# Performance work log

Hardware: AMD Instinct MI355X
Metric: run time of the kernel (lower is better)

The kernel has to match this reference:

```python
"""Hybrid YOCO-style autoregressive decoder trunk (DEPTH layers, all mixers causal).

Layers 0 .. DEPTH//2-1 (mixer A): gated short convolution y = W_out(B * conv3(C * (W_in x))).
Layers DEPTH//2 .. DEPTH-1 (mixer B): native sparse attention with compressed-block,
selected-block (top-n, gathered) and sliding-window branches, merged by sigmoid gates.
All key/value-side quantities of mixer B (three K/V pairs, compressed block keys/values)
are computed ONCE from the residual stream after the last mixer-A layer and shared by
every mixer-B layer; each B layer owns its query / gate projection and output projection.
Every layer: half-step SwiGLU FFN, token mixer, half-step SwiGLU FFN (macaron); every
sub-layer is wrapped in sandwich RMSNorm and adaLN shift/scale/gate from c.
Positions: ALiBi linear penalties (no rotation) in all attention branches.

Inputs: x (BATCH, SEQ, D_MODEL), c (BATCH, D_MODEL), weights from setup_inputs().
Output: (BATCH, SEQ, D_MODEL).
"""
import jax
import jax.numpy as jnp
from jax import lax

D_MODEL = 1024
BATCH = 8
SEQ = 4096
DEPTH = 4

N_HEADS = 16
HEAD_DIM = D_MODEL // N_HEADS
N_KV_GROUPS = 4
HEADS_PER_GROUP = N_HEADS // N_KV_GROUPS
N_BRANCH = 3
CMP_LEN = 32
CMP_STRIDE = 16
CMP_HIDDEN = 4 * HEAD_DIM
SLC_LEN = 64
SLC_TOP_N = 16
WINDOW = 512
Q_BLOCK = 64
D_FF = 2816
CONV_WIDTH = 3
RMS_EPS = 1e-6
NEG_INF = -1e30
FORCE_SCORE = 1e30


def rms_norm(x, g):
    x32 = x.astype(jnp.float32)
    y = x32 * lax.rsqrt(jnp.mean(x32 * x32, axis=-1, keepdims=True) + RMS_EPS)
    return (y * g.astype(jnp.float32)).astype(x.dtype)


def masked_softmax(s, mask):
    s = jnp.where(mask, s, NEG_INF)
    m = jnp.max(s, axis=-1, keepdims=True)
    e = jnp.where(mask, jnp.exp(s - m), 0.0)
    return e / jnp.maximum(jnp.sum(e, axis=-1, keepdims=True), 1e-30)


def alibi_slopes():
    h = jnp.arange(1, N_HEADS + 1, dtype=jnp.float32)
    return jnp.exp2(-8.0 * h / N_HEADS).reshape(N_KV_GROUPS, HEADS_PER_GROUP)


def modulate_pre(x, g_pre, shift, scale):
    return rms_norm(x, g_pre) * (1.0 + scale[:, None, :]) + shift[:, None, :]


def gated_post_add(x, y, g_post, gate, weight):
    return x + weight * gate[:, None, :] * rms_norm(y, g_post)


def swiglu_ffn(h, w_in, w_out):
    g, u = jnp.split(h @ w_in, 2, axis=-1)
    return (jax.nn.silu(g) * u) @ w_out


def causal_shift(v, n):
    if n == 0:
        return v
    return jnp.pad(v[:, :-n], ((0, 0), (n, 0), (0, 0)))


def short_conv_mixer(h, w_in, conv_w, w_out):
    b_gate, c_gate, u = jnp.split(h @ w_in, 3, axis=-1)
    v = c_gate * u
    y = sum(conv_w[k] * causal_shift(v, CONV_WIDTH - 1 - k) for k in range(CONV_WIDTH))
    return (b_gate * y) @ w_out


def build_shared_kv(x, c, kv_norm_g, kv_ada_w, kv_ada_b, kv_w, cmp_pos, cmp_w1, cmp_w2):
    '''K/V side of every NSA branch, computed once from the residual stream x.'''
    B, S, _ = x.shape
    G, dh = N_KV_GROUPS, HEAD_DIM
    shift, scale = jnp.split(jax.nn.silu(c) @ kv_ada_w + kv_ada_b, 2, axis=-1)
    h = modulate_pre(x, kv_norm_g, shift, scale)
    kv = (h @ kv_w).reshape(B, S, N_BRANCH, 2, G, dh)
    kv = jnp.transpose(kv, (2, 3, 0, 4, 1, 5))
    n_cmp = (S - CMP_LEN) // CMP_STRIDE + 1
    tok = jnp.arange(n_cmp)[:, None] * CMP_STRIDE + jnp.arange(CMP_LEN)[None, :]
    blocks = kv[0][:, :, :, tok] + cmp_pos[:, None, None, None]
    blocks = blocks.reshape(2, B, G, n_cmp, CMP_LEN * dh)
    hid = jax.nn.gelu(jnp.einsum('kbgnf,kfh->kbgnh', blocks, cmp_w1))
    kv_cmp = jnp.einsum('kbgnh,khd->kbgnd', hid, cmp_w2)
    kv_slc = kv[1].reshape(2, B, G, S // SLC_LEN, SLC_LEN, dh)
    kv_win = jnp.pad(kv[2], ((0, 0), (0, 0), (0, 0), (WINDOW, 0), (0, 0)))
    return kv_cmp, kv_slc, kv_win


def nsa_mixer(h, kv_cmp, kv_slc, kv_win, w_in, w_out):
    B, S, _ = h.shape
    G, R, dh = N_KV_GROUPS, HEADS_PER_GROUP, HEAD_DIM
    f32 = jnp.float32
    proj = h @ w_in
    q = proj[..., :N_HEADS * dh].reshape(B, S, G, R, dh) * (dh ** -0.5)
    gates = jax.nn.sigmoid(proj[..., N_HEADS * dh:].astype(f32)).reshape(B, S, N_BRANCH, G, R)
    k_cmp, v_cmp = kv_cmp[0], kv_cmp[1]
    k_slc, v_slc = kv_slc[0], kv_slc[1]
    k_win, v_win = kv_win[0], kv_win[1]
    n_cmp = k_cmp.shape[2]
    n_slc = k_slc.shape[2]
    top_n = min(SLC_TOP_N, n_slc)
    cmp_start = jnp.arange(n_cmp) * CMP_STRIDE
    cmp_end = cmp_start + CMP_LEN - 1
    slc_start = jnp.arange(n_slc) * SLC_LEN
    overlap = ((cmp_start[:, None] < slc_start[None, :] + SLC_LEN)
               & (cmp_end[:, None] >= slc_start[None, :])).astype(f32)
    slopes = alibi_slopes()
    sl5 = slopes[None, :, :, None, None]
    bi = jnp.arange(B)[:, None, None, None]
    gi = jnp.arange(G)[None, :, None, None]
    blk = jnp.arange(n_slc)

    def attend_block(qi):
        q0 = qi * Q_BLOCK
        qb = lax.dynamic_slice_in_dim(q, q0, Q_BLOCK, axis=1)
        t = q0 + jnp.arange(Q_BLOCK)
        d_cmp = t[:, None] - cmp_end[None, :]
        s = jnp.einsum('bqgrd,bgnd->bgrqn', qb, k_cmp, preferred_element_type=f32)
        s = s - sl5 * d_cmp.astype(f32)
        p_cmp = masked_softmax(s, d_cmp >= 0)
        o_cmp = jnp.einsum('bgrqn,bgnd->bqgrd', p_cmp.astype(v_cmp.dtype), v_cmp)
        imp = jnp.einsum('bgrqn,nj->bgqj', p_cmp, overlap)
        cur = t // SLC_LEN
        forced = (blk[None, :] == 0) | (blk[None, :] == cur[:, None]) | (blk[None, :] == cur[:, None] - 1)
        future = slc_start[None, :] > t[:, None]
        imp = jnp.where(forced, FORCE_SCORE, jnp.where(future, NEG_INF, imp))
        _, idx = lax.top_k(imp, top_n)
        k_sel = k_slc[bi, gi, idx]
        v_sel = v_slc[bi, gi, idx]
        d_sel = t[None, None, :, None, None] - (idx[..., None] * SLC_LEN + jnp.arange(SLC_LEN))
        s = jnp.einsum('bqgrd,bgqnld->bgrqnl', qb, k_sel, preferred_element_type=f32)
        s = s - slopes[None, :, :, None, None, None] * d_sel[:, :, None].astype(f32)
        s = s.reshape(B, G, R, Q_BLOCK, top_n * SLC_LEN)
        m_sel = (d_sel >= 0)[:, :, None].reshape(B, G, 1, Q_BLOCK, top_n * SLC_LEN)
        p_sel = masked_softmax(s, m_sel).reshape(B, G, R, Q_BLOCK, top_n, SLC_LEN)
        o_sel = jnp.einsum('bgrqnl,bgqnld->bqgrd', p_sel.astype(v_sel.dtype), v_sel)
        kw = lax.dynamic_slice_in_dim(k_win, q0, WINDOW + Q_BLOCK, axis=2)
        vw = lax.dynamic_slice_in_dim(v_win, q0, WINDOW + Q_BLOCK, axis=2)
        spos = q0 - WINDOW + jnp.arange(WINDOW + Q_BLOCK)
        d_win = t[:, None] - spos[None, :]
        m_win = (d_win >= 0) & (d_win < WINDOW) & (spos[None, :] >= 0)
        s = jnp.einsum('bqgrd,bgkd->bgrqk', qb, kw, preferred_element_type=f32)
        s = s - sl5 * d_win.astype(f32)
        p_win = masked_softmax(s, m_win)
        o_win = jnp.einsum('bgrqk,bgkd->bqgrd', p_win.astype(vw.dtype), vw)
        g = lax.dynamic_slice_in_dim(gates, q0, Q_BLOCK, axis=1)
        o = (g[:, :, 0, :, :, None] * o_cmp.astype(f32)
             + g[:, :, 1, :, :, None] * o_sel.astype(f32)
             + g[:, :, 2, :, :, None] * o_win.astype(f32))
        return o.astype(h.dtype)

    o = lax.map(attend_block, jnp.arange(S // Q_BLOCK))
    o = jnp.moveaxis(o, 0, 1).reshape(B, S, N_HEADS * dh)
    return o @ w_out


def setup_inputs(seed: int = 0) -> dict:
    key = jax.random.key(seed)
    ks = jax.random.split(key, 20)
    f32 = jnp.float32
    D = D_MODEL
    n_a = DEPTH // 2
    n_b = DEPTH - n_a
    kv_cols = N_BRANCH * 2 * N_KV_GROUPS * HEAD_DIM

    def dense(k, shape, fan_in):
        return jax.random.normal(k, shape, f32) * fan_in ** -0.5

    def small(k, shape, s):
        return jax.random.normal(k, shape, f32) * s

    return {
        "x": jax.random.normal(ks[0], (BATCH, SEQ, D), f32),
        "c": jax.random.normal(ks[1], (BATCH, D), f32),
        "ada_w": dense(ks[2], (DEPTH, D, 9 * D), D),
        "ada_b": small(ks[3], (DEPTH, 9 * D), 0.01),
        "norm_g": 1.0 + small(ks[4], (DEPTH, 3, 2, D), 0.05),
        "ffn_w_in": dense(ks[5], (DEPTH, 2, D, 2 * D_FF), D),
        "ffn_w_out": dense(ks[6], (DEPTH, 2, D_FF, D), D_FF),
        "a_w_in": dense(ks[7], (n_a, D, 3 * D), D),
        "a_conv": dense(ks[8], (n_a, CONV_WIDTH, D), CONV_WIDTH),
        "a_w_out": dense(ks[9], (n_a, D, D), D),
        "kv_norm_g": 1.0 + small(ks[10], (D,), 0.05),
        "kv_ada_w": dense(ks[11], (D, 2 * D), D),
        "kv_ada_b": small(ks[12], (2 * D,), 0.01),
        "kv_w": dense(ks[13], (D, kv_cols), D),
        "cmp_pos": small(ks[14], (2, CMP_LEN, HEAD_DIM), 0.1),
        "cmp_w1": dense(ks[15], (2, CMP_LEN * HEAD_DIM, CMP_HIDDEN), CMP_LEN * HEAD_DIM),
        "cmp_w2": dense(ks[16], (2, CMP_HIDDEN, HEAD_DIM), CMP_HIDDEN),
        "b_w_in": dense(ks[17], (n_b, D, N_HEADS * HEAD_DIM + N_BRANCH * N_HEADS), D),
        "b_w_out": dense(ks[18], (n_b, N_HEADS * HEAD_DIM, D), N_HEADS * HEAD_DIM),
    }


def reference(x, c, ada_w, ada_b, norm_g, ffn_w_in, ffn_w_out, a_w_in, a_conv, a_w_out,
              kv_norm_g, kv_ada_w, kv_ada_b, kv_w, cmp_pos, cmp_w1, cmp_w2, b_w_in, b_w_out):
    B = x.shape[0]
    D = x.shape[-1]
    n_a = DEPTH // 2
    kv_cmp = kv_slc = kv_win = None
    for layer in range(DEPTH):
        if layer == n_a:
            kv_cmp, kv_slc, kv_win = build_shared_kv(
                x, c, kv_norm_g, kv_ada_w, kv_ada_b, kv_w, cmp_pos, cmp_w1, cmp_w2)
        mod = (jax.nn.silu(c) @ ada_w[layer] + ada_b[layer]).reshape(B, 3, 3, D)
        g = norm_g[layer]
        h = modulate_pre(x, g[0, 0], mod[:, 0, 0], mod[:, 0, 1])
        y = swiglu_ffn(h, ffn_w_in[layer, 0], ffn_w_out[layer, 0])
        x = gated_post_add(x, y, g[0, 1], mod[:, 0, 2], 0.5)
        h = modulate_pre(x, g[1, 0], mod[:, 1, 0], mod[:, 1, 1])
        if layer < n_a:
            y = short_conv_mixer(h, a_w_in[layer], a_conv[layer], a_w_out[layer])
        else:
            y = nsa_mixer(h, kv_cmp, kv_slc, kv_win, b_w_in[layer - n_a], b_w_out[layer - n_a])
        x = gated_post_add(x, y, g[1, 1], mod[:, 1, 2], 1.0)
        h = modulate_pre(x, g[2, 0], mod[:, 2, 0], mod[:, 2, 1])
        y = swiglu_ffn(h, ffn_w_in[layer, 1], ffn_w_out[layer, 1])
        x = gated_post_add(x, y, g[2, 1], mod[:, 2, 2], 0.5)
    return x
```

## Files before the change

kernel.hip:

```cpp
#include <hip/hip_runtime.h>
#include <hip/hip_cooperative_groups.h>
#include <cstdio>
#include <cstdint>
namespace cg = cooperative_groups;
namespace pg8 {
#define PG8_LAS __attribute__((address_space(3)))
typedef unsigned short bf16_t;
typedef short bf16x8 __attribute__((ext_vector_type(8)));
typedef float f32x4 __attribute__((ext_vector_type(4)));
typedef unsigned u32x4 __attribute__((ext_vector_type(4)));
constexpr int BM = 256, BK = 64, HALF = 128, HTB = HALF * BK * 2  , STAGE_BYTES = 8 * HTB, NXCD = 8, WGM = 8;

__host__ __device__ __forceinline__ int lds_byte(int r, int c) { const int st = (r >> 4) * 2 + (c >> 5), rr = r & 15, cc = c & 31, ob = rr * 64 + cc * 2; return st * 1024 + (ob ^ (((ob >> 9) & 1) << 5)); }
__host__ __device__ __forceinline__ void stage_rc(int b, int& R, int& C) { const int st = b / 1024, sb = b % 1024, swz = sb ^ (((sb >> 9) & 1) << 5); R = (st >> 1) * 16 + swz / 64; C = (st & 1) * 32 + (swz % 64) / 2; }
__host__ __device__ __forceinline__ int perm32(int rho) { const int n = rho >> 4, i = rho & 15; return 8 * (i >> 2) + 4 * n + (i & 3); }

struct Unit { int pm, pn; };
struct Gemm { const bf16_t* A; const bf16_t* Bt; int M, N, K, lda; };

struct StaticOrder {
    int nM, nN, nwg, G, c;
    __host__ __device__ void init(int M, int N, int G_, int c_) { nM = M / BM; nN = N / BM; nwg = nM * nN; G = G_; c = c_; }
    __host__ __device__ bool next(int i, Unit& u) const {
        const long L = (long)i * G + c; if (L >= nwg) return false;
// ... 123 lines not shown
    }
    PG8_WAIT_V(0);
    if constexpr (!ALIGN_EPI) { if (wr == 0) PG8_BAR; }
    PG8_BAR;
    if constexpr (Epi::AFTER_DRAIN) { E.fused(acc, cur, wr, wc, fr, fq, lds, wid, lane); S.done(cur); }
#undef PG8_SA
#undef PG8_SB
#undef PG8_STAGE
#undef PG8_LDA
#undef PG8_LDB
#undef PG8_MMA
#undef PG8_WAIT_V
#undef PG8_WAIT_L
#undef PG8_BAR
#undef PG8_SCHED
}
}
#define LAS __attribute__((address_space(3)))
using pg8::bf16_t; using pg8::bf16x8; using pg8::f32x4; using pg8::u32x4; using pg8::cvt_pk_bf16;
typedef float f32x16 __attribute__((ext_vector_type(16)));
typedef int i32x4 __attribute__((ext_vector_type(4)));
typedef unsigned u32x2 __attribute__((ext_vector_type(2)));
typedef float f32x2 __attribute__((ext_vector_type(2)));

constexpr int T = 32768, D = 1024, FF = 2816, SEQ = 4096, NBATCH = 8;
constexpr int NPH = 45;
constexpr float EPS = 1e-6f, LOG2E = 1.4426950408889634f;
constexpr size_t MiB = 1u << 20;
constexpr size_t WS_FIN = 0;
constexpr size_t WS_FOUT = WS_FIN + 88 * MiB;
constexpr size_t WS_AIN = WS_FOUT + 44 * MiB;
constexpr size_t WS_AOUT = WS_AIN + 12 * MiB;
constexpr size_t WS_KVW = WS_AOUT + 4 * MiB;
constexpr size_t WS_CW1 = WS_KVW + 3 * MiB;
constexpr size_t WS_BIN = WS_CW1 + 2 * MiB;
constexpr size_t WS_BOUT = WS_BIN + 5 * MiB;
constexpr size_t WS_MOD = WS_BOUT + 4 * MiB;
constexpr size_t WS_KVMOD = WS_MOD + 4ull * 8 * 9216 * 4;
constexpr size_t WS_CBIAS = WS_KVMOD + 8ull * 2048 * 4;
constexpr size_t WS_H = WS_MOD + 2 * MiB;
constexpr size_t WS_HID = WS_H + 64 * MiB;
constexpr size_t WS_Y = WS_HID + 176 * MiB;
constexpr size_t WS_PART = WS_Y + 64 * MiB;
constexpr size_t WS_GATES = WS_PART + 2 * MiB;
constexpr size_t WS_KC = WS_GATES + 6 * MiB;
constexpr size_t WS_KS = WS_KC + 33 * MiB;
constexpr size_t WS_KW = WS_KS + 16 * MiB;
constexpr size_t WS_VST = WS_KW + 16 * MiB;
constexpr size_t WS_VWT = WS_VST + 16 * MiB;
constexpr size_t WS_HIDC = WS_VWT + 16 * MiB;
constexpr size_t WS_KCMP = WS_HIDC + 8 * MiB;
constexpr size_t WS_VCMPT = WS_KCMP + 1 * MiB;
constexpr size_t WS_BAR = WS_VCMPT + 1 * MiB;
constexpr size_t WS_END = WS_BAR + 1 * MiB;
constexpr int LDS_BYTES = 135168;

struct Params { const float* in[19]; float* out; unsigned char* ws; int ph_lo, ph_hi; };
enum { I_X = 0, I_C, I_ADAW, I_ADAB, I_NORMG, I_FIN, I_FOUT, I_AIN, I_ACONV, I_AOUT, I_KVNG, I_KVADAW, I_KVADAB, I_KVW, I_CPOS, I_CW1, I_CW2, I_BIN, I_BOUT };

__device__ __forceinline__ float bf2f(unsigned short b) { return __uint_as_float((unsigned)b << 16); }
__device__ __forceinline__ float fexp2(float x) { return __builtin_amdgcn_exp2f(x); }
__device__ __forceinline__ float frcp(float x) { return __builtin_amdgcn_rcpf(x); }
__device__ __forceinline__ float silu_f(float g) { return g * frcp(1.f + fexp2(-g * LOG2E)); }
__device__ __forceinline__ float wave_sum(float v) {
#pragma unroll
    for (int o = 1; o < 64; o <<= 1) v += __shfl_xor(v, o);
    return v;
}
template <class Tp> __device__ __forceinline__ Tp* uptr(Tp* p) { const unsigned long long v = (unsigned long long)p; const unsigned lo = __builtin_amdgcn_readfirstlane((unsigned)v), hi = __builtin_amdgcn_readfirstlane((unsigned)(v >> 32)); typedef __attribute__((address_space(1))) Tp* gptr_t; gptr_t gp = (gptr_t)(((unsigned long long)hi << 32) | lo); return (Tp*)gp; }
#define LDS_WAIT() asm volatile("s_waitcnt lgkmcnt(0)" ::: "memory")

namespace pg8 {
__device__ __forceinline__ u32x4 pack8(const f32x4 a, const f32x4 b) { u32x4 w; w.x = cvt_pk_bf16(a[0], a[1]); w.y = cvt_pk_bf16(a[2], a[3]); w.z = cvt_pk_bf16(b[0], b[1]); w.w = cvt_pk_bf16(b[2], b[3]); return w; }
struct EpiSwiglu {
    static constexpr bool PERM = true, AFTER_DRAIN = false;
    bf16_t* O;
    __device__ __forceinline__ void operator()(const f32x4 (&acc)[2][2][4][2], const Unit& u, int wr, int wc, int fr, int fq) const {
        const int row0 = u.pm * BM + wr * 64 + fr, col0 = u.pn * 128 + wc * 32 + 8 * fq;
#pragma unroll
        for (int ai = 0; ai < 2; ++ai)
#pragma unroll
            for (int m = 0; m < 4; ++m) {
                f32x4 h0, h1;
#pragma unroll
                for (int e = 0; e < 4; ++e) { h0[e] = silu_f(acc[ai][0][m][0][e]) * acc[ai][1][m][0][e]; h1[e] = silu_f(acc[ai][0][m][1][e]) * acc[ai][1][m][1][e]; }
                *(u32x4*)(O + (size_t)(row0 + ai * HALF + m * 16) * FF + col0) = pack8(h0, h1);
            }
    }
};
struct EpiY {
    static constexpr bool PERM = true, AFTER_DRAIN = false;
    bf16_t* Y; float* part;
    __device__ __forceinline__ void operator()(const f32x4 (&acc)[2][2][4][2], const Unit& u, int wr, int wc, int fr, int fq) const {
        const int row0 = u.pm * BM + wr * 64 + fr, col0 = u.pn * BM + wc * 32 + 8 * fq;
#pragma unroll
        for (int ai = 0; ai < 2; ++ai)
#pragma unroll
            for (int m = 0; m < 4; ++m) {
                const int row = row0 + ai * HALF + m * 16; float ss = 0.f;
#pragma unroll
                for (int bj = 0; bj < 2; ++bj) {
                    const f32x4 a = acc[ai][bj][m][0], b = acc[ai][bj][m][1];
                    ss += (a[0] * a[0] + a[1] * a[1]) + (a[2] * a[2] + a[3] * a[3]) + (b[0] * b[0] + b[1] * b[1]) + (b[2] * b[2] + b[3] * b[3]);
                    *(u32x4*)(Y + (size_t)row * D + col0 + bj * HALF) = pack8(a, b);
                }
                ss += __shfl_xor(ss, 16); ss += __shfl_xor(ss, 32);
                if (fq == 0) part[(size_t)row * 16 + u.pn * 4 + wc] = ss;
            }
    }
};
struct EpiConvIn {
    static constexpr bool PERM = true, AFTER_DRAIN = false;
    bf16_t* V; bf16_t* Bg;
    __device__ __forceinline__ void operator()(const f32x4 (&acc)[2][2][4][2], const Unit& u, int wr, int wc, int fr, int fq) const {
        const int row0 = u.pm * BM + wr * 64 + fr;
        if (u.pn < 8) {
            const int col0 = u.pn * 128 + wc * 32 + 8 * fq;
#pragma unroll
            for (int ai = 0; ai < 2; ++ai)
#pragma unroll
                for (int m = 0; m < 4; ++m)
                    *(u32x4*)(V + (size_t)(row0 + ai * HALF + m * 16) * D + col0) = pack8(acc[ai][0][m][0] * acc[ai][1][m][0], acc[ai][0][m][1] * acc[ai][1][m][1]);
        } else {
            const int col0 = (u.pn - 8) * BM + wc * 32 + 8 * fq;
#pragma unroll
            for (int ai = 0; ai < 2; ++ai)
#pragma unroll
                for (int m = 0; m < 4; ++m)
#pragma unroll
                    for (int bj = 0; bj < 2; ++bj)
                        *(u32x4*)(Bg + (size_t)(row0 + ai * HALF + m * 16) * D + col0 + bj * HALF) = pack8(acc[ai][bj][m][0], acc[ai][bj][m][1]);
        }
    }
};
struct EpiQG {
    static constexpr bool PERM = true, AFTER_DRAIN = false;
    bf16_t* Q; float* G;
    __device__ __forceinline__ void operator()(const f32x4 (&acc)[2][2][4][2], const Unit& u, int wr, int wc, int fr, int fq) const {
        const int row0 = u.pm * BM + wr * 64 + fr;
        if (u.pn < 4) {
            const int col0 = u.pn * BM + wc * 32 + 8 * fq; const float sc = 0.125f * LOG2E;
#pragma unroll
            for (int ai = 0; ai < 2; ++ai)
#pragma unroll
                for (int m = 0; m < 4; ++m)
#pragma unroll
                    for (int bj = 0; bj < 2; ++bj)
                        *(u32x4*)(Q + (size_t)(row0 + ai * HALF + m * 16) * D + col0 + bj * HALF) = pack8(acc[ai][bj][m][0] * sc, acc[ai][bj][m][1] * sc);
        } else {
            const int col0 = wc * 32 + 8 * fq;
            if (col0 < 48) {
#pragma unroll
                for (int ai = 0; ai < 2; ++ai)
#pragma unroll
                    for (int m = 0; m < 4; ++m) {
                        float* gp = G + (size_t)(row0 + ai * HALF + m * 16) * 48 + col0;
#pragma unroll
                        for (int n = 0; n < 2; ++n) { f32x4 s;
#pragma unroll
                            for (int e = 0; e < 4; ++e) s[e] = frcp(1.f + fexp2(-acc[ai][0][m][n][e] * LOG2E));
                            *(f32x4*)(gp + 4 * n) = s; }
                    }
            }
        }
    }
};
struct EpiKV {
    static constexpr bool PERM = true, AFTER_DRAIN = false;
    bf16_t *KC, *KS, *KW, *VSt, *VWt;
    __device__ __forceinline__ void operator()(const f32x4 (&acc)[2][2][4][2], const Unit& u, int wr, int wc, int fr, int fq) const {
        const int br = u.pn >> 1, kv = u.pn & 1;
        const int row0 = u.pm * BM + wr * 64 + fr, b = row0 >> 12;
        const int d0 = (wc & 1) * 32 + 8 * fq;
        if (br == 0 || kv == 0) {
            bf16_t* base = br == 0 ? KC + (size_t)kv * 32 * 4096 * 64 : (br == 1 ? KS : KW);
#pragma unroll
            for (int ai = 0; ai < 2; ++ai)
#pragma unroll
                for (int m = 0; m < 4; ++m)
#pragma unroll
                    for (int bj = 0; bj < 2; ++bj) {
                        const int s = (row0 + ai * HALF + m * 16) & 4095, g = 2 * bj + (wc >> 1);
                        *(u32x4*)(base + ((size_t)(b * 4 + g) * 4096 + s) * 64 + d0) = pack8(acc[ai][bj][m][0], acc[ai][bj][m][1]);
                    }
        } else {
            bf16_t* base = br == 1 ? VSt : VWt;
#pragma unroll
            for (int ai = 0; ai < 2; ++ai)
#pragma unroll
                for (int m = 0; m < 4; ++m)
#pragma unroll
                    for (int bj = 0; bj < 2; ++bj) {
                        const int s = (row0 + ai * HALF + m * 16) & 4095, g = 2 * bj + (wc >> 1);
                        bf16_t* p = base + (((size_t)(b * 4 + g) * 64 + (s >> 6)) * 64 + d0) * 64 + (s & 63);
                        const u32x4 w = pack8(acc[ai][bj][m][0], acc[ai][bj][m][1]);
                        p[0 * 64] = (bf16_t)(w.x & 0xffffu); p[1 * 64] = (bf16_t)(w.x >> 16); p[2 * 64] = (bf16_t)(w.y & 0xffffu); p[3 * 64] = (bf16_t)(w.y >> 16);
                        p[4 * 64] = (bf16_t)(w.z & 0xffffu); p[5 * 64] = (bf16_t)(w.z >> 16); p[6 * 64] = (bf16_t)(w.w & 0xffffu); p[7 * 64] = (bf16_t)(w.w >> 16);
                    }
        }
    }
};
struct EpiCmp1 {
    static constexpr bool PERM = true, AFTER_DRAIN = false;
    bf16_t* O; const float* cbias;
    __device__ __forceinline__ void operator()(const f32x4 (&acc)[2][2][4][2], const Unit& u, int wr, int wc, int fr, int fq) const {
        const int row0 = u.pm * BM + wr * 64 + fr, col0 = wc * 32 + 8 * fq;
#pragma unroll
        for (int bj = 0; bj < 2; ++bj) {
            const f32x4 b0 = *(const f32x4*)(cbias + u.pn * 256 + col0 + bj * HALF), b1 = *(const f32x4*)(cbias + u.pn * 256 + col0 + bj * HALF + 4);
#pragma unroll
            for (int ai = 0; ai < 2; ++ai)
#pragma unroll
                for (int m = 0; m < 4; ++m) {
                    f32x4 x0 = acc[ai][bj][m][0] + b0, x1 = acc[ai][bj][m][1] + b1;
#pragma unroll
                    for (int e = 0; e < 4; ++e) {
                        { const float x = x0[e], z = 1.5957691216f * (x + 0.044715f * x * x * x); x0[e] = x * frcp(1.f + fexp2(-z * LOG2E)); }
                        { const float x = x1[e], z = 1.5957691216f * (x + 0.044715f * x * x * x); x1[e] = x * frcp(1.f + fexp2(-z * LOG2E)); }
                    }
                    *(u32x4*)(O + (size_t)(row0 + ai * HALF + m * 16) * 256 + col0 + bj * HALF) = pack8(x0, x1);
                }
        }
    }
};
struct DiagOrder {
    int G, c;
    __device__ bool next(int i, Unit& u) const { const int L = i * G + c; if (L >= 64) return false; u.pm = L; u.pn = L >> 5; return true; }
    __device__ __forceinline__ void a_ready(const Unit&) const {}
    __device__ __forceinline__ void done(const Unit&) const {}
};
}
struct Ctx { LAS unsigned char* lds; int tid, lane, wave, G, bid; };

__device__ __forceinline__ void conv_item(const float* W, int ldw, int ncv, int src_col0, int K, bf16_t* WT, int dst_row0, int kb, LAS float* scr, int lane) {
    const int k0 = 64 * kb, col = src_col0 + (lane & 31); const bool ok = col < ncv;
    float wv[32];
#pragma unroll
    for (int i = 0; i < 32; ++i) { const int kk = 2 * i + (lane >> 5); wv[i] = ok ? W[(size_t)(k0 + kk) * ldw + col] : 0.f; }
#pragma unroll
    for (int i = 0; i < 32; ++i) { const int kk = 2 * i + (lane >> 5); scr[kk * 33 + (lane & 31)] = wv[i]; }
    LDS_WAIT(); asm volatile("" ::: "memory");
    const int c = lane & 7;
#pragma unroll
    for (int j = 0; j < 4; ++j) { const int n = (lane >> 3) + 8 * j; const LAS float* s = scr + (8 * c) * 33 + n;
        u32x4 o; o.x = cvt_pk_bf16(s[0 * 33], s[1 * 33]); o.y = cvt_pk_bf16(s[2 * 33], s[3 * 33]); o.z = cvt_pk_bf16(s[4 * 33], s[5 * 33]); o.w = cvt_pk_bf16(s[6 * 33], s[7 * 33]);
        *(u32x4*)(WT + (size_t)(dst_row0 + n) * K + k0 + 8 * c) = o; }
    LDS_WAIT(); asm volatile("" ::: "memory");
}
#define PIN(k) uptr(LP->in[k])
__device__ __forceinline__ void p0_phase(const Ctx& X, const LAS Params* LP) {
    unsigned char* ws = uptr(LP->ws);
    LAS float* sc = (LAS float*)X.lds;
    LAS float* red = (LAS float*)(X.lds + 32768);
    for (int i = X.tid; i < 8192; i += 512) { const int b = i >> 10, k = i & 1023; sc[k * 8 + b] = silu_f(PIN(I_C)[i]); }
    __syncthreads();
    for (int it = X.bid; it < 152; it += X.G) {
        const float* W; const float* bias; float* out; int N, cb;
        if (it < 144) { const int l = it / 36; cb = it % 36; N = 9216; W = PIN(I_ADAW) + (size_t)l * 1024 * 9216; bias = PIN(I_ADAB) + l * 9216; out = (float*)(ws + WS_MOD) + (size_t)l * 8 * 9216; }
        else { cb = it - 144; N = 2048; W = PIN(I_KVADAW); bias = PIN(I_KVADAB); out = (float*)(ws + WS_KVMOD); }
        f32x4 a[8];
#pragma unroll
        for (int b = 0; b < 8; ++b) a[b] = (f32x4){0.f, 0.f, 0.f, 0.f};
        const float* wp = W + (size_t)(128 * X.wave) * N + 256 * cb + 4 * X.lane;
#pragma unroll 1
        for (int k0 = 0; k0 < 128; k0 += 8) {
            f32x4 w[8];
#pragma unroll
            for (int k = 0; k < 8; ++k) w[k] = *(const f32x4*)(wp + (size_t)(k0 + k) * N);
#pragma unroll
            for (int k = 0; k < 8; ++k) { const f32x4 s0 = *(const LAS f32x4*)(sc + (128 * X.wave + k0 + k) * 8), s1 = *(const LAS f32x4*)(sc + (128 * X.wave + k0 + k) * 8 + 4);
                a[0] += w[k] * s0[0]; a[1] += w[k] * s0[1]; a[2] += w[k] * s0[2]; a[3] += w[k] * s0[3]; a[4] += w[k] * s1[0]; a[5] += w[k] * s1[1]; a[6] += w[k] * s1[2]; a[7] += w[k] * s1[3]; }
        }
#pragma unroll
        for (int b = 0; b < 8; ++b) *(LAS f32x4*)(red + ((X.wave * 8 + b) * 256 + 4 * X.lane)) = a[b];
        __syncthreads();
#pragma unroll
        for (int r4 = 0; r4 < 4; ++r4) { const int o = X.tid + 512 * r4, b = o >> 8, col = o & 255; float s = bias[256 * cb + col];
#pragma unroll
            for (int w = 0; w < 8; ++w) s += red[(w * 8 + b) * 256 + col];
            out[(size_t)b * N + 256 * cb + col] = s; }
// ... 16 lines not shown
      for (int it = base; it < base + 8; ++it) {
        int r = it;
        if (r < 22528) { const int id = r / 2816, q = r % 2816, nb = q >> 4, kb = q & 15, pn = nb >> 3, jb = nb & 7;
            conv_item(PIN(I_FIN) + (size_t)id * 1024 * 5632, 5632, 5632, (jb >> 2) * 2816 + 128 * pn + 32 * (jb & 3), 1024, (bf16_t*)(ws + WS_FIN) + (size_t)id * 5632 * 1024, 32 * nb, kb, scr, X.lane); continue; } r -= 22528;
        if (r < 11264) { const int id = r / 1408, q = r % 1408, nb = q / 44, kb = q % 44;
            conv_item(PIN(I_FOUT) + (size_t)id * 2816 * 1024, 1024, 1024, 32 * nb, 2816, (bf16_t*)(ws + WS_FOUT) + (size_t)id * 1024 * 2816, 32 * nb, kb, scr, X.lane); continue; } r -= 11264;
        if (r < 3072) { const int id = r / 1536, q = r % 1536, nb = q >> 4, kb = q & 15, pn = nb >> 3, jb = nb & 7;
            const int src = pn < 8 ? ((jb >> 2) ? 2048 : 1024) + 128 * pn + 32 * (jb & 3) : 256 * (pn - 8) + 32 * jb;
            conv_item(PIN(I_AIN) + (size_t)id * 1024 * 3072, 3072, 3072, src, 1024, (bf16_t*)(ws + WS_AIN) + (size_t)id * 3072 * 1024, 32 * nb, kb, scr, X.lane); continue; } r -= 3072;
        if (r < 1024) { const int id = r / 512, q = r % 512, nb = q >> 4, kb = q & 15;
            conv_item(PIN(I_AOUT) + (size_t)id * 1024 * 1024, 1024, 1024, 32 * nb, 1024, (bf16_t*)(ws + WS_AOUT) + (size_t)id * 1024 * 1024, 32 * nb, kb, scr, X.lane); continue; } r -= 1024;
        if (r < 768) { const int nb = r >> 4, kb = r & 15;
            conv_item(PIN(I_KVW), 1536, 1536, 32 * nb, 1024, (bf16_t*)(ws + WS_KVW), 32 * nb, kb, scr, X.lane); continue; } r -= 768;
        if (r < 512) { const int id = r / 256, q = r % 256, nb = q >> 5, kb = q & 31;
            conv_item(PIN(I_CW1) + (size_t)id * 2048 * 256, 256, 256, 32 * nb, 2048, (bf16_t*)(ws + WS_CW1) + (size_t)id * 256 * 2048, 32 * nb, kb, scr, X.lane); continue; } r -= 512;
        if (r < 1280) { const int id = r / 640, q = r % 640, nb = q >> 4, kb = q & 15;
            conv_item(PIN(I_BIN) + (size_t)id * 1024 * 1072, 1072, 1072, 32 * nb, 1024, (bf16_t*)(ws + WS_BIN) + (size_t)id * 1280 * 1024, 32 * nb, kb, scr, X.lane); continue; } r -= 1280;
        { const int id = r / 512, q = r % 512, nb = q >> 4, kb = q & 15;
            conv_item(PIN(I_BOUT) + (size_t)id * 1024 * 1024, 1024, 1024, 32 * nb, 1024, (bf16_t*)(ws + WS_BOUT) + (size_t)id * 1024 * 1024, 32 * nb, kb, scr, X.lane); }
      }
    }
}

struct UpdArgs { const float* xin; float* xout; const bf16_t* y; const float* part; const float* gate; const float* gpost; float w; int bstride;
                 const float* gpre; const float* shift; const float* scale; bf16_t* h; const float* gpre2; const float* shift2; const float* scale2; bf16_t* h2; };
__device__ __forceinline__ void update_phase(const Ctx& X, const UpdArgs& A) {
    constexpr int R = 2;
    const int gw = X.bid * 8 + X.wave, NGW = X.G * 8, c0 = 4 * X.lane;
    for (int row0 = gw; row0 < T; row0 += R * NGW) {
        f32x4 xv[R][4]; u32x2 yy[R][4]; f32x4 pp[R][4];
#pragma unroll
        for (int q = 0; q < R; ++q) { const int row = min(row0 + q * NGW, T - 1);
#pragma unroll
            for (int j = 0; j < 4; ++j) xv[q][j] = *(const f32x4*)(A.xin + (size_t)row * D + c0 + 256 * j);
            if (A.y) {
#pragma unroll
                for (int j = 0; j < 4; ++j) { yy[q][j] = *(const u32x2*)(A.y + (size_t)row * D + c0 + 256 * j); pp[q][j] = *(const f32x4*)(A.part + (size_t)row * 16 + 4 * j); }
            }
        }
#pragma unroll
        for (int q = 0; q < R; ++q) { const int row = row0 + q * NGW; if (row < T) {
            const int b = row >> 12;
            if (A.y) {
                const float ssq = ((pp[q][0][0] + pp[q][0][1]) + (pp[q][0][2] + pp[q][0][3])) + ((pp[q][1][0] + pp[q][1][1]) + (pp[q][1][2] + pp[q][1][3])) + ((pp[q][2][0] + pp[q][2][1]) + (pp[q][2][2] + pp[q][2][3])) + ((pp[q][3][0] + pp[q][3][1]) + (pp[q][3][2] + pp[q][3][3]));
                const float rs = A.w * __builtin_amdgcn_rsqf(ssq * (1.f / D) + EPS);
#pragma unroll
                for (int j = 0; j < 4; ++j) { const int c = c0 + 256 * j;
                    const f32x4 gt = *(const f32x4*)(A.gate + (size_t)b * A.bstride + c), gp = *(const f32x4*)(A.gpost + c);
                    const f32x4 yv = {__uint_as_float(yy[q][j].x << 16), __uint_as_float(yy[q][j].x & 0xffff0000u), __uint_as_float(yy[q][j].y << 16), __uint_as_float(yy[q][j].y & 0xffff0000u)};
                    xv[q][j] = xv[q][j] + gt * gp * yv * rs; }
            }
            if (A.xout) {
#pragma unroll
                for (int j = 0; j < 4; ++j) *(f32x4*)(A.xout + (size_t)row * D + c0 + 256 * j) = xv[q][j];
            }
            if (A.h) {
                float s = 0.f;
#pragma unroll
                for (int j = 0; j < 4; ++j) s += (xv[q][j][0] * xv[q][j][0] + xv[q][j][1] * xv[q][j][1]) + (xv[q][j][2] * xv[q][j][2] + xv[q][j][3] * xv[q][j][3]);
                const float r = __builtin_amdgcn_rsqf(wave_sum(s) * (1.f / D) + EPS);
#pragma unroll
                for (int j = 0; j < 4; ++j) { const int c = c0 + 256 * j;
                    const f32x4 g = *(const f32x4*)(A.gpre + c), sh = *(const f32x4*)(A.shift + (size_t)b * A.bstride + c), scl = *(const f32x4*)(A.scale + (size_t)b * A.bstride + c);
                    const f32x4 hv = xv[q][j] * r * g * (scl + 1.f) + sh; u32x2 o; o.x = cvt_pk_bf16(hv[0], hv[1]); o.y = cvt_pk_bf16(hv[2], hv[3]);
                    *(u32x2*)(A.h + (size_t)row * D + c) = o; }
                if (A.h2) {
#pragma unroll
                    for (int j = 0; j < 4; ++j) { const int c = c0 + 256 * j;
                        const f32x4 g = *(const f32x4*)(A.gpre2 + c), sh = *(const f32x4*)(A.shift2 + (size_t)b * 2048 + c), scl = *(const f32x4*)(A.scale2 + (size_t)b * 2048 + c);
                        const f32x4 hv = xv[q][j] * r * g * (scl + 1.f) + sh; u32x2 o; o.x = cvt_pk_bf16(hv[0], hv[1]); o.y = cvt_pk_bf16(hv[2], hv[3]);
                        *(u32x2*)(A.h2 + (size_t)row * D + c) = o; }
                }
            }
        } }
    }
}

__device__ __forceinline__ void unpack8(const u32x4 w, float (&f)[8]) {
    f[0] = __uint_as_float(w.x << 16); f[1] = __uint_as_float(w.x & 0xffff0000u); f[2] = __uint_as_float(w.y << 16); f[3] = __uint_as_float(w.y & 0xffff0000u);
    f[4] = __uint_as_float(w.z << 16); f[5] = __uint_as_float(w.z & 0xffff0000u); f[6] = __uint_as_float(w.w << 16); f[7] = __uint_as_float(w.w & 0xffff0000u);
}
__device__ __forceinline__ void conv_phase(const Ctx& X, const bf16_t* V, const bf16_t* Bg, const float* cw, bf16_t* Z) {
    const int gt = X.bid * 512 + X.tid, NT = X.G * 512;
    for (int i = gt; i < T * 128; i += NT) {
        const int row = i >> 7, c = (i & 127) * 8, s = row & 4095;
        const u32x4 z0 = {0u, 0u, 0u, 0u};
        const u32x4 v2 = *(const u32x4*)(V + (size_t)row * D + c), v1 = s >= 1 ? *(const u32x4*)(V + (size_t)(row - 1) * D + c) : z0, v0 = s >= 2 ? *(const u32x4*)(V + (size_t)(row - 2) * D + c) : z0;
        const u32x4 bb = *(const u32x4*)(Bg + (size_t)row * D + c);
        float a0[8], a1[8], a2[8], bf[8], o[8]; unpack8(v0, a0); unpack8(v1, a1); unpack8(v2, a2); unpack8(bb, bf);
#pragma unroll
        for (int e = 0; e < 8; ++e) o[e] = bf[e] * (cw[c + e] * a0[e] + cw[D + c + e] * a1[e] + cw[2 * D + c + e] * a2[e]);
        u32x4 w; w.x = cvt_pk_bf16(o[0], o[1]); w.y = cvt_pk_bf16(o[2], o[3]); w.z = cvt_pk_bf16(o[4], o[5]); w.w = cvt_pk_bf16(o[6], o[7]);
        *(u32x4*)(Z + (size_t)row * D + c) = w;
    }
}

__device__ __forceinline__ void cmp2_phase(const Ctx& X, const bf16_t* hidc, const float* w2, bf16_t* kcmp, bf16_t* vcmpT) {
    const int gt = X.bid * 512 + X.tid, NT = X.G * 512;
    for (int i = gt; i < 16384 * 16; i += NT) {
        const int row = i >> 4, c = (i & 15) * 4, kv = row >> 13, rr = row & 8191;
        const float* w = w2 + (size_t)kv * 256 * 64 + c; const bf16_t* hp = hidc + (size_t)row * 256;
        f32x4 a = {0.f, 0.f, 0.f, 0.f};
        for (int k = 0; k < 256; k += 8) { float hf[8]; unpack8(*(const u32x4*)(hp + k), hf);
#pragma unroll
            for (int e = 0; e < 8; ++e) a += *(const f32x4*)(w + (size_t)(k + e) * 64) * hf[e]; }
        if (kv == 0) { u32x2 o; o.x = cvt_pk_bf16(a[0], a[1]); o.y = cvt_pk_bf16(a[2], a[3]); *(u32x2*)(kcmp + (size_t)rr * 64 + c) = o; }
        else { const int bg = rr >> 8, n = rr & 255; bf16_t* p = vcmpT + (((size_t)bg * 4 + (n >> 6)) * 64 + c) * 64 + (n & 63); const unsigned w0 = cvt_pk_bf16(a[0], a[1]), w1 = cvt_pk_bf16(a[2], a[3]);
            p[0] = (bf16_t)(w0 & 0xffffu); p[64] = (bf16_t)(w0 >> 16); p[128] = (bf16_t)(w1 & 0xffffu); p[192] = (bf16_t)(w1 >> 16); }
    }
}
struct AttnArgs { const bf16_t* Q; const float* gates; const bf16_t *kcmp, *vcmpT, *KS, *VSt, *KW, *VWt; bf16_t* O; };

__device__ __forceinline__ void load_k(bf16x8 (&kf)[4], const bf16_t* Kb, int key0, int jr, int h) {
    const bf16x8* p = (const bf16x8*)(Kb + (size_t)(key0 + jr) * 64 + h * 8);
#pragma unroll
    for (int ks = 0; ks < 4; ++ks) kf[ks] = p[2 * ks];
}
__device__ __forceinline__ void load_v(bf16x8 (&vf)[4], const bf16_t* Vt, int ldv, int key0, int j, int h) {
#pragma unroll
    for (int s = 0; s < 2; ++s)
#pragma unroll
        for (int dt = 0; dt < 2; ++dt) vf[s * 2 + dt] = *(const bf16x8*)(Vt + (size_t)(dt * 32 + j) * ldv + key0 + 16 * s + 8 * h);
}
__device__ __forceinline__ f32x16 qk_mma(const bf16x8 (&kf)[4], const bf16x8 (&qf)[4], const f32x16& bc) {
    f32x16 acc = __builtin_amdgcn_mfma_f32_32x32x16_bf16(kf[0], qf[0], bc, 0, 0, 0);
#pragma unroll
    for (int ks = 1; ks < 4; ++ks) acc = __builtin_amdgcn_mfma_f32_32x32x16_bf16(kf[ks], qf[ks], acc, 0, 0, 0);
    return acc;
}
__device__ __forceinline__ void pv_mma(f32x16 (&o)[2], const bf16x8 (&vf)[4], const f32x16& p) {
#pragma unroll
    for (int s = 0; s < 2; ++s) {
        u32x4 w; w.x = cvt_pk_bf16(p[8 * s + 0], p[8 * s + 1]); w.y = cvt_pk_bf16(p[8 * s + 2], p[8 * s + 3]); w.z = cvt_pk_bf16(p[8 * s + 4], p[8 * s + 5]); w.w = cvt_pk_bf16(p[8 * s + 6], p[8 * s + 7]);
        const bf16x8 pb = __builtin_bit_cast(bf16x8, w);
#pragma unroll
        for (int dt = 0; dt < 2; ++dt) o[dt] = __builtin_amdgcn_mfma_f32_32x32x16_bf16(vf[s * 2 + dt], pb, o[dt], 0, 0, 0);
    }
}
__device__ __forceinline__ void pf_block(const bf16_t* Kb, const bf16_t* Vt, int ldv, int key0, int lane, LAS unsigned* junk) {
    __builtin_amdgcn_global_load_lds((const unsigned*)(Kb + (size_t)(key0 + lane) * 64), junk, 4, 0, 0);
    __builtin_amdgcn_global_load_lds((const unsigned*)(Vt + (size_t)lane * ldv + key0), junk, 4, 0, 0);
}
__device__ __forceinline__ unsigned run_mask(int kstart, int lo, int hi) {
    const int a = max(lo - kstart, 0), b = min(hi - kstart, 7);
    return a <= b ? ((1u << (b + 1)) - 1u) & ~((1u << a) - 1u) : 0u;
}
__device__ __forceinline__ float max16(const f32x16& s) {
    float a = fmaxf(fmaxf(s[0], s[1]), s[2]), b = fmaxf(fmaxf(s[3], s[4]), s[5]), c = fmaxf(fmaxf(s[6], s[7]), s[8]), d = fmaxf(fmaxf(s[9], s[10]), s[11]), e = fmaxf(fmaxf(s[12], s[13]), s[14]);
    return fmaxf(fmaxf(fmaxf(a, b), fmaxf(c, d)), fmaxf(e, s[15]));
}
__device__ __forceinline__ void softmax_step(f32x16& s, bool full, unsigned vm, float off, float& m, float& l, f32x16 (&o)[2], bool lane_on = true) {
    if (!full) {
#pragma unroll
        for (int v = 0; v < 16; ++v) s[v] = ((vm >> v) & 1u) ? s[v] : -1e30f;
    }
    float tm = max16(s);
    if (full && !lane_on) tm = -1e30f;
    tm = fmaxf(tm, __shfl_xor(tm, 32)) + off;
    const float mn = fmaxf(m, tm);
    if (__any(mn > m)) { const float al = fexp2(m - mn); l *= al; o[0] = o[0] * al; o[1] = o[1] * al; }
    m = mn; const float ml = (full && !lane_on) ? 3e38f : mn - off;
    float ps = 0.f;
    if (full) {
#pragma unroll
        for (int v = 0; v < 16; ++v) { const float p = fexp2(s[v] - ml); s[v] = p; ps += p; }
    } else {
#pragma unroll
        for (int v = 0; v < 16; ++v) { const float p = ((vm >> v) & 1u) ? fexp2(s[v] - ml) : 0.f; s[v] = p; ps += p; }
    }
    l += ps;
}

__device__ __forceinline__ void softmax_step64(f32x16& s1, f32x16& s0, float off1, float off0, bool lane_on, float& m, float& l, f32x16 (&o)[2]) {
    float tm = fmaxf(max16(s1) + off1, max16(s0) + off0);
    if (!lane_on) tm = -1e30f;
    tm = fmaxf(tm, __shfl_xor(tm, 32));
// ... 255 lines not shown
    return b;
}
__device__ __forceinline__ void xcd_barrier_complete(unsigned* bar, unsigned x, unsigned& nloc, unsigned& nx) {
    const unsigned G = gridDim.x * gridDim.y * gridDim.z;
    unsigned sum, cnt, mine, sp = 0u;
    for (;;) {
        sum = 0u; cnt = 0u; mine = 0u;
#pragma unroll
        for (unsigned j = 0; j < 16; ++j) { const unsigned c = xb_ld(&bar[XB_XCNT(j)]); sum += c; cnt += (c > 0u) ? 1u : 0u; mine = (j == x) ? c : mine; }
        if (sum == G) break;
        __builtin_amdgcn_s_sleep(1);
        if ((++sp & 255u) == 0u) { if (xb_ld(&bar[XB_TMO])) break; if (sp > XB_SPIN_CAP) { atomicAdd(&bar[XB_TMO], 1u); break; } }
    }
    nloc = mine > 0u ? mine : 1u; nx = cnt > 0u ? cnt : 1u;
}

__device__ __forceinline__ void xcd_barrier(const XcdBarrier& b) {
    asm volatile("s_waitcnt vmcnt(0)" ::: "memory");
    __syncthreads();
    if (threadIdx.x == 0) {
        unsigned* bar = b.bar;
        __builtin_amdgcn_s_waitcnt(0);
        unsigned nloc = b.st[0], nx = b.st[1];
        if (nloc == 0u) { xcd_barrier_complete(bar, b.x, nloc, nx); b.st[0] = nloc; b.st[1] = nx; }
        const unsigned old = xb_add(&bar[XB_XSUB(b.x)], 1u);
        const unsigned gen = old / nloc;
        if (old + 1u == (gen + 1u) * nloc) {
            __builtin_amdgcn_fence(__ATOMIC_RELEASE, "agent");
            asm volatile("s_waitcnt vmcnt(0)" ::: "memory");
            const unsigned og = xb_add(&bar[XB_TOP], 1u);
            const unsigned tg = og / nx;
            if (og + 1u == (tg + 1u) * nx) xb_add(&bar[XB_TOPGEN], 1u);
            else XB_SPIN(xb_ld(&bar[XB_TOPGEN]) == tg, bar);
            __builtin_amdgcn_fence(__ATOMIC_ACQUIRE, "agent");
            xb_add(&bar[XB_XGEN(b.x)], 1u);
            asm volatile("s_waitcnt vmcnt(0)" ::: "memory");
        } else {
            XB_SPIN(xb_ld(&bar[XB_XGEN(b.x)]) == gen, bar);
            __builtin_amdgcn_fence(__ATOMIC_ACQUIRE, "agent");
            asm volatile("s_waitcnt vmcnt(0)" ::: "memory");
        }
    }
    __syncthreads();
}

__global__ void __launch_bounds__(512, 2) yoco_fwd(Params Pk) {
    extern __shared__ __attribute__((aligned(16))) unsigned char lds_raw[];
    cg::grid_group grid = cg::this_grid();
    { LAS Params* LP = (LAS Params*)((LAS unsigned char*)lds_raw); if (threadIdx.x == 0) {
#pragma unroll
        for (int i = 0; i < 19; ++i) LP->in[i] = Pk.in[i];
        LP->out = Pk.out; LP->ws = Pk.ws; LP->ph_lo = Pk.ph_lo; LP->ph_hi = Pk.ph_hi; } }
    volatile LAS unsigned* xb_st = (volatile LAS unsigned*)((LAS unsigned char*)lds_raw + 192);
    if (threadIdx.x == 0) { xb_st[0] = 0u; xb_st[1] = 0u; }
    unsigned* const xb_words = (unsigned*)(Pk.ws + WS_BAR);
    if (blockIdx.x == 0) { for (int i = threadIdx.x; i < XCD_BAR_WORDS + 128; i += 512) __hip_atomic_store(xb_words + i, 0u, __ATOMIC_RELAXED, __HIP_MEMORY_SCOPE_AGENT); }
    asm volatile("s_waitcnt vmcnt(0)" ::: "memory");
    __syncthreads();
    const int ph_lo = Pk.ph_lo, ph_hi = Pk.ph_hi;
    grid.sync();
    (void)xcd_barrier_post(xb_words, xb_st);
    {
        int tid_ = threadIdx.x, g_ = gridDim.x, b_ = blockIdx.x; asm volatile("" : "+v"(tid_), "+s"(g_), "+s"(b_));
        Ctx X; X.lds = (LAS unsigned char*)lds_raw + 256; X.tid = tid_; X.lane = X.tid & 63; X.wave = __builtin_amdgcn_readfirstlane(X.tid >> 6); X.G = g_; X.bid = b_;
        p0_phase(X, (const LAS Params*)(X.lds - 256)); __syncthreads();
        XcdBarrier xbar; xbar.bar = xb_words; xbar.x = xb_xcc_id(); xbar.st = xb_st; xcd_barrier(xbar);
    }
    int dupflag_ = 0; (void)dupflag_;
    for (int ph = ph_lo < 1 ? 1 : ph_lo; ph < ph_hi; ++ph) {
        int cur_st_ = -1; (void)cur_st_;
        asm volatile("" ::: "memory");
        int tid_ = threadIdx.x, g_ = gridDim.x, b_ = blockIdx.x; asm volatile("" : "+v"(tid_), "+s"(g_), "+s"(b_));
        Ctx X; X.lds = (LAS unsigned char*)lds_raw + 256; X.tid = tid_; X.lane = X.tid & 63; X.wave = __builtin_amdgcn_readfirstlane(X.tid >> 6); X.G = g_; X.bid = b_;
        Params P;
        { const LAS Params* LP = (const LAS Params*)(X.lds - 256);
          P.in[I_X] = uptr(LP->in[I_X]); P.in[I_NORMG] = uptr(LP->in[I_NORMG]); P.in[I_ACONV] = uptr(LP->in[I_ACONV]); P.in[I_KVNG] = uptr(LP->in[I_KVNG]); P.in[I_CW2] = uptr(LP->in[I_CW2]);
          P.out = uptr(LP->out); P.ws = uptr(LP->ws); }
        unsigned char* ws = P.ws;
        bf16_t* const H = (bf16_t*)(ws + WS_H); bf16_t* const HID = (bf16_t*)(ws + WS_HID); bf16_t* const HID2 = (bf16_t*)(ws + WS_HID + 64 * MiB); bf16_t* const Y = (bf16_t*)(ws + WS_Y);
        float* const PART = (float*)(ws + WS_PART); float* const GATES = (float*)(ws + WS_GATES);
        const float* const MOD = (const float*)(ws + WS_MOD); const float* const KVMOD = (const float*)(ws + WS_KVMOD);
        const float* const NG = P.in[I_NORMG];
        if (ph == 1) {
            UpdArgs U{}; U.xin = P.in[I_X]; U.xout = P.out; U.bstride = 9216; U.gpre = NG; U.shift = MOD; U.scale = MOD + 1024; U.h = H;

#ifndef SKIP_UPD
update_phase(X, U);
#endif

        } else {
            int p = ph - 2, l, st;
            if (p < 20) { l = p / 10; st = p % 10; } else if (p < 23) { l = 2; st = 10 + (p - 20); } else { p -= 23; l = 2 + p / 10; st = p % 10; }
            cur_st_ = st;
            const float* modl = MOD + (size_t)l * 8 * 9216; const float* ngl = NG + (size_t)l * 6 * 1024;
            if (st == 0 || st == 7) {
                const int s = st == 0 ? 0 : 1;
                pg8::Gemm g{H, (const bf16_t*)(ws + WS_FIN) + (size_t)(l * 2 + s) * 5632 * 1024, T, 5632, 1024, 1024}; pg8::StaticOrder S; S.init(T, 5632, X.G, X.bid);
                pg8::EpiSwiglu E{HID};

#ifndef REP_G1
#define REP_G1 1
#endif
for (int rep_ = 0; rep_ < REP_G1; ++rep_) pg8::gemm_phase<pg8::EpiSwiglu, pg8::StaticOrder, true, true>(X.lds, g, S, E, X.tid);

            } else if (st == 1 || st == 8 || st == 5) {
                pg8::Gemm g;
                if (st == 5) { g = pg8::Gemm{l < 2 ? H : HID2, l < 2 ? (const bf16_t*)(ws + WS_AOUT) + (size_t)l * 1024 * 1024 : (const bf16_t*)(ws + WS_BOUT) + (size_t)(l - 2) * 1024 * 1024, T, 1024, 1024, 1024}; }
                else { g = pg8::Gemm{HID, (const bf16_t*)(ws + WS_FOUT) + (size_t)(l * 2 + (st == 8 ? 1 : 0)) * 1024 * 2816, T, 1024, 2816, 2816}; }
                pg8::StaticOrder S; S.init(T, 1024, X.G, X.bid);
                pg8::EpiY E{Y, PART};

pg8::gemm_phase<pg8::EpiY, pg8::StaticOrder, true, true>(X.lds, g, S, E, X.tid);

            } else if (st == 2 || st == 6 || st == 9) {
                const int sub = st == 2 ? 0 : (st == 6 ? 1 : 2);
                UpdArgs U{}; U.xin = P.out; U.xout = P.out; U.y = Y; U.part = PART; U.gate = modl + (sub * 3 + 2) * 1024; U.gpost = ngl + (sub * 2 + 1) * 1024; U.w = sub == 1 ? 1.0f : 0.5f; U.bstride = 9216;
                if (sub < 2) { U.gpre = ngl + ((sub + 1) * 2) * 1024; U.shift = modl + ((sub + 1) * 3) * 1024; U.scale = modl + ((sub + 1) * 3 + 1) * 1024; U.h = H; }
                else if (l < 3) { U.gpre = ngl + 6 * 1024; U.shift = modl + 8 * 9216; U.scale = modl + 8 * 9216 + 1024; U.h = H;
                    if (l == 1) { U.gpre2 = P.in[I_KVNG]; U.shift2 = KVMOD; U.scale2 = KVMOD + 1024; U.h2 = HID; } }

#ifndef SKIP_UPD
update_phase(X, U);
#endif

            } else if (st == 3) {
                if (l < 2) {
                    pg8::Gemm g{H, (const bf16_t*)(ws + WS_AIN) + (size_t)l * 3072 * 1024, T, 3072, 1024, 1024}; pg8::StaticOrder S; S.init(T, 3072, X.G, X.bid);
                    pg8::EpiConvIn E{HID, HID2};

#ifndef SKIP_G3
pg8::gemm_phase<pg8::EpiConvIn, pg8::StaticOrder, true, true>(X.lds, g, S, E, X.tid);
#endif

                } else {
                    pg8::Gemm g{H, (const bf16_t*)(ws + WS_BIN) + (size_t)(l - 2) * 1280 * 1024, T, 1280, 1024, 1024}; pg8::StaticOrder S; S.init(T, 1280, X.G, X.bid);
                    pg8::EpiQG E{HID, GATES};

#ifndef SKIP_G3B
pg8::gemm_phase<pg8::EpiQG, pg8::StaticOrder, true, true>(X.lds, g, S, E, X.tid);
#endif

                }
            } else if (st == 4) {
                if (l < 2) {
#ifndef SKIP_CONV
conv_phase(X, HID, HID2, P.in[I_ACONV] + (size_t)l * 3 * 1024, H);
#endif
}
                else { AttnArgs A{HID, GATES, (const bf16_t*)(ws + WS_KCMP), (const bf16_t*)(ws + WS_VCMPT), (const bf16_t*)(ws + WS_KS), (const bf16_t*)(ws + WS_VST), (const bf16_t*)(ws + WS_KW), (const bf16_t*)(ws + WS_VWT), HID2};

#ifndef REP_ATTN
#define REP_ATTN 1
#endif
attn_phase(X, A);
#ifdef PROBE_ATTN_MODE
{ AttnArgs A2 = A; A2.O = Y; attn_phase(X, A2, PROBE_ATTN_MODE); }
#endif
 }
            } else if (st == 10) {
                pg8::Gemm g{HID, (const bf16_t*)(ws + WS_KVW), T, 1536, 1024, 1024}; pg8::StaticOrder S; S.init(T, 1536, X.G, X.bid);
                pg8::EpiKV E{(bf16_t*)(ws + WS_KC), (bf16_t*)(ws + WS_KS), (bf16_t*)(ws + WS_KW), (bf16_t*)(ws + WS_VST), (bf16_t*)(ws + WS_VWT)};

#ifndef SKIP_GK
pg8::gemm_phase<pg8::EpiKV, pg8::StaticOrder, true, true>(X.lds, g, S, E, X.tid);
#endif

            } else if (st == 11) {
                pg8::Gemm g{(const bf16_t*)(ws + WS_KC), (const bf16_t*)(ws + WS_CW1), 16384, 512, 2048, 1024}; pg8::DiagOrder S{X.G, X.bid};
                pg8::EpiCmp1 E{(bf16_t*)(ws + WS_HIDC), (const float*)(ws + WS_CBIAS)};

#ifndef SKIP_CM1
pg8::gemm_phase<pg8::EpiCmp1, pg8::DiagOrder, true, true>(X.lds, g, S, E, X.tid);
#endif

            } else if (st == 12) {

#ifndef SKIP_CM2
cmp2_phase(X, (const bf16_t*)(ws + WS_HIDC), P.in[I_CW2], (bf16_t*)(ws + WS_KCMP), (bf16_t*)(ws + WS_VCMPT));
#endif

            }
        }
        if (ph + 1 < ph_hi) { XcdBarrier xbar; xbar.bar = (unsigned*)(ws + WS_BAR); xbar.x = xb_xcc_id(); xbar.st = (volatile LAS unsigned*)((LAS unsigned char*)lds_raw + 192); xcd_barrier(xbar);
#ifdef PROBE_EXTRA_SYNC
            xcd_barrier(xbar);
#endif
        }
#ifdef PROBE_DUP_ST
        if (cur_st_ == PROBE_DUP_ST && !dupflag_) { dupflag_ = 1; --ph; } else dupflag_ = 0;
#endif
    }
}

extern "C" void kernel_launch(void* const* d_in, const int* in_sizes, int n_in, void* d_out, int out_size, void* d_ws, size_t ws_size, hipStream_t stream) {
    static int grid = 0;
    if (grid == 0) {
        if (n_in != 19 || out_size != T * D || ws_size < WS_END) { fprintf(stderr, "kernel_launch: unexpected shapes (n_in %d, out %d, ws %zu < %zu)\n", n_in, out_size, ws_size, (size_t)WS_END); grid = -1; return; }
        int dev = 0, cus = 0, per_cu = 0;
        (void)hipGetDevice(&dev); (void)hipDeviceGetAttribute(&cus, hipDeviceAttributeMultiprocessorCount, dev);
// ... 15 lines not shown
```

Measured before the change: 7.440 ms.

## Cheapen SwiGLU epilogue, pack transposed V stores, batch conv loads, drop initial copy

Four separate tweaks. The SwiGLU epilogue now computes silu as g*u*rcp(1+exp2(-g*log2e)) using fast exp2 and reciprocal intrinsics. The transposed V epilogue swaps neighbouring lanes with DPP so each lane writes 32-bit words instead of eight scattered 16-bit stores. The conv phase issues loads for two elements per thread before computing. The first update phase no longer copies x into the output buffer, since the first gated add now reads x directly from the input.

```diff
diff --git a/kernel.hip b/kernel.hip
--- a/kernel.hip
+++ b/kernel.hip
@@ -229,8 +229,14 @@
 #pragma unroll
             for (int m = 0; m < 4; ++m) {
                 f32x4 h0, h1;
-#pragma unroll
-                for (int e = 0; e < 4; ++e) { h0[e] = silu_f(acc[ai][0][m][0][e]) * acc[ai][1][m][0][e]; h1[e] = silu_f(acc[ai][0][m][1][e]) * acc[ai][1][m][1][e]; }
+                { const f32x4 g0 = acc[ai][0][m][0], g1 = acc[ai][0][m][1], u0 = acc[ai][1][m][0], u1 = acc[ai][1][m][1];
+                  const f32x4 m0 = g0 * (-LOG2E), m1 = g1 * (-LOG2E); f32x4 d0, d1;
+#pragma unroll
+                  for (int e = 0; e < 4; ++e) { d0[e] = fexp2(m0[e]); d1[e] = fexp2(m1[e]); }
+                  d0 = d0 + 1.f; d1 = d1 + 1.f;
+#pragma unroll
+                  for (int e = 0; e < 4; ++e) { d0[e] = frcp(d0[e]); d1[e] = frcp(d1[e]); }
+                  h0 = (g0 * u0) * d0; h1 = (g1 * u1) * d1; }
                 *(u32x4*)(O + (size_t)(row0 + ai * HALF + m * 16) * FF + col0) = pack8(h0, h1);
             }
     }
@@ -341,8 +347,13 @@
                         const int s = (row0 + ai * HALF + m * 16) & 4095, g = 2 * bj + (wc >> 1);
                         bf16_t* p = base + (((size_t)(b * 4 + g) * 64 + (s >> 6)) * 64 + d0) * 64 + (s & 63);
                         const u32x4 w = pack8(acc[ai][bj][m][0], acc[ai][bj][m][1]);
-                        p[0 * 64] = (bf16_t)(w.x & 0xffffu); p[1 * 64] = (bf16_t)(w.x >> 16); p[2 * 64] = (bf16_t)(w.y & 0xffffu); p[3 * 64] = (bf16_t)(w.y >> 16);
-                        p[4 * 64] = (bf16_t)(w.z & 0xffffu); p[5 * 64] = (bf16_t)(w.z >> 16); p[6 * 64] = (bf16_t)(w.w & 0xffffu); p[7 * 64] = (bf16_t)(w.w >> 16);
+                        const unsigned n0 = (unsigned)__builtin_amdgcn_mov_dpp((int)w.x, 0xB1, 0xf, 0xf, true), n1 = (unsigned)__builtin_amdgcn_mov_dpp((int)w.y, 0xB1, 0xf, 0xf, true),
+                                       n2 = (unsigned)__builtin_amdgcn_mov_dpp((int)w.z, 0xB1, 0xf, 0xf, true), n3 = (unsigned)__builtin_amdgcn_mov_dpp((int)w.w, 0xB1, 0xf, 0xf, true);
+                        const bool odd = s & 1; unsigned* q = (unsigned*)(p + (odd ? 64 - 1 : 0));
+                        q[0 * 64] = odd ? ((n0 >> 16) | (w.x & 0xffff0000u)) : ((w.x & 0xffffu) | (n0 << 16));
+                        q[1 * 64] = odd ? ((n1 >> 16) | (w.y & 0xffff0000u)) : ((w.y & 0xffffu) | (n1 << 16));
+                        q[2 * 64] = odd ? ((n2 >> 16) | (w.z & 0xffff0000u)) : ((w.z & 0xffffu) | (n2 << 16));
+                        q[3 * 64] = odd ? ((n3 >> 16) | (w.w & 0xffff0000u)) : ((w.w & 0xffffu) | (n3 << 16));
                     }
         }
     }
@@ -525,16 +536,20 @@
 }
 __device__ __forceinline__ void conv_phase(const Ctx& X, const bf16_t* V, const bf16_t* Bg, const float* cw, bf16_t* Z) {
     const int gt = X.bid * 512 + X.tid, NT = X.G * 512;
-    for (int i = gt; i < T * 128; i += NT) {
-        const int row = i >> 7, c = (i & 127) * 8, s = row & 4095;
-        const u32x4 z0 = {0u, 0u, 0u, 0u};
-        const u32x4 v2 = *(const u32x4*)(V + (size_t)row * D + c), v1 = s >= 1 ? *(const u32x4*)(V + (size_t)(row - 1) * D + c) : z0, v0 = s >= 2 ? *(const u32x4*)(V + (size_t)(row - 2) * D + c) : z0;
-        const u32x4 bb = *(const u32x4*)(Bg + (size_t)row * D + c);
-        float a0[8], a1[8], a2[8], bf[8], o[8]; unpack8(v0, a0); unpack8(v1, a1); unpack8(v2, a2); unpack8(bb, bf);
-#pragma unroll
-        for (int e = 0; e < 8; ++e) o[e] = bf[e] * (cw[c + e] * a0[e] + cw[D + c + e] * a1[e] + cw[2 * D + c + e] * a2[e]);
-        u32x4 w; w.x = cvt_pk_bf16(o[0], o[1]); w.y = cvt_pk_bf16(o[2], o[3]); w.z = cvt_pk_bf16(o[4], o[5]); w.w = cvt_pk_bf16(o[6], o[7]);
-        *(u32x4*)(Z + (size_t)row * D + c) = w;
+    for (int i0 = gt; i0 < T * 128; i0 += 2 * NT) {
+        u32x4 v0[2], v1[2], v2[2], bb[2]; int rw[2], cc[2]; bool ok[2];
+#pragma unroll
+        for (int q = 0; q < 2; ++q) { const int i = i0 + q * NT; ok[q] = i < T * 128; const int ii = ok[q] ? i : i0; const int row = ii >> 7, c = (ii & 127) * 8, sq = row & 4095; rw[q] = row; cc[q] = c;
+            const u32x4 z0 = {0u, 0u, 0u, 0u};
+            v2[q] = *(const u32x4*)(V + (size_t)row * D + c); v1[q] = sq >= 1 ? *(const u32x4*)(V + (size_t)(row - 1) * D + c) : z0; v0[q] = sq >= 2 ? *(const u32x4*)(V + (size_t)(row - 2) * D + c) : z0;
+            bb[q] = *(const u32x4*)(Bg + (size_t)row * D + c); }
+#pragma unroll
+        for (int q = 0; q < 2; ++q) if (ok[q]) { const int c = cc[q];
+            float a0[8], a1[8], a2[8], bf[8], o[8]; unpack8(v0[q], a0); unpack8(v1[q], a1); unpack8(v2[q], a2); unpack8(bb[q], bf);
+#pragma unroll
+            for (int e = 0; e < 8; ++e) o[e] = bf[e] * (cw[c + e] * a0[e] + cw[D + c + e] * a1[e] + cw[2 * D + c + e] * a2[e]);
+            u32x4 w; w.x = cvt_pk_bf16(o[0], o[1]); w.y = cvt_pk_bf16(o[2], o[3]); w.z = cvt_pk_bf16(o[4], o[5]); w.w = cvt_pk_bf16(o[6], o[7]);
+            *(u32x4*)(Z + (size_t)rw[q] * D + c) = w; }
     }
 }
 
@@ -956,7 +971,7 @@
         const float* const MOD = (const float*)(ws + WS_MOD); const float* const KVMOD = (const float*)(ws + WS_KVMOD);
         const float* const NG = P.in[I_NORMG];
         if (ph == 1) {
-            UpdArgs U{}; U.xin = P.in[I_X]; U.xout = P.out; U.bstride = 9216; U.gpre = NG; U.shift = MOD; U.scale = MOD + 1024; U.h = H;
+            UpdArgs U{}; U.xin = P.in[I_X]; U.xout = nullptr; U.bstride = 9216; U.gpre = NG; U.shift = MOD; U.scale = MOD + 1024; U.h = H;
 
 #ifndef SKIP_UPD
 update_phase(X, U);
@@ -988,7 +1003,7 @@
 
             } else if (st == 2 || st == 6 || st == 9) {
                 const int sub = st == 2 ? 0 : (st == 6 ? 1 : 2);
-                UpdArgs U{}; U.xin = P.out; U.xout = P.out; U.y = Y; U.part = PART; U.gate = modl + (sub * 3 + 2) * 1024; U.gpost = ngl + (sub * 2 + 1) * 1024; U.w = sub == 1 ? 1.0f : 0.5f; U.bstride = 9216;
+                UpdArgs U{}; U.xin = (l == 0 && sub == 0) ? P.in[I_X] : P.out; U.xout = P.out; U.y = Y; U.part = PART; U.gate = modl + (sub * 3 + 2) * 1024; U.gpost = ngl + (sub * 2 + 1) * 1024; U.w = sub == 1 ? 1.0f : 0.5f; U.bstride = 9216;
                 if (sub < 2) { U.gpre = ngl + ((sub + 1) * 2) * 1024; U.shift = modl + ((sub + 1) * 3) * 1024; U.scale = modl + ((sub + 1) * 3 + 1) * 1024; U.h = H; }
                 else if (l < 3) { U.gpre = ngl + 6 * 1024; U.shift = modl + 8 * 9216; U.scale = modl + 8 * 9216 + 1024; U.h = H;
                     if (l == 1) { U.gpre2 = P.in[I_KVNG]; U.shift2 = KVMOD; U.scale2 = KVMOD + 1024; U.h2 = HID; } }
```

Measured after the change: 7.394 ms. About the same (-0.6%).
